# Kernel tuning notes

Hardware: AMD Instinct MI355X
Metric: run time of the kernel (lower is better)

Reference implementation:

```python
import math
import jax
import jax.numpy as jnp
from jax import lax

D_MODEL = 1024
BATCH = 8
SEQ = 4096
DEPTH = 4

GRID_W = 64
CTX_LEN = 256
N_EVEN = (DEPTH + 1) // 2
N_ODD = DEPTH // 2
EPS = 1e-6
NEG_INF = -1e30

MLA_HEADS = D_MODEL // 128
MLA_NOPE = 64
MLA_ROPE = 32
MLA_V = 64
MLA_QK = MLA_NOPE + MLA_ROPE
MLA_Q_RANK = 256
MLA_KV_RANK = 128
MLA_WIDTH = MLA_HEADS * MLA_V
MLA_SCALE = 1.0 / math.sqrt(MLA_QK)
ROPE_BASE = 10000.0
Q_BLOCK = 128

S5_CH = 16
S5_GROUPS = D_MODEL // 32
S5_WIDTH = S5_GROUPS * S5_CH
S5_STATE = 64
S5_DT_MIN = 0.001
S5_DT_MAX = 0.1

EV_S1 = MLA_Q_RANK
EV_S2 = EV_S1 + MLA_KV_RANK
EV_S3 = EV_S2 + MLA_ROPE
EV_S4 = EV_S3 + MLA_WIDTH
EV_S5 = EV_S4 + S5_WIDTH
EVEN_IN = EV_S5 + S5_WIDTH

NA_HEADS = D_MODEL // 64
NA_DH = 64
NA_WIDTH = NA_HEADS * NA_DH
NA_KH = 8
NA_KW = 16
NA_SCALE = 1.0 / math.sqrt(NA_DH)
ODD_IN = 4 * NA_WIDTH


def rmsnorm(x, g):
    xf = x.astype(jnp.float32)
    y = xf * lax.rsqrt(jnp.mean(xf * xf, axis=-1, keepdims=True) + EPS)
    return (y * g.astype(jnp.float32)).astype(x.dtype)


def softmax_f32(s):
    return jax.nn.softmax(s.astype(jnp.float32), axis=-1)


def axial_rope_tables(n_tok):
    t = jnp.arange(n_tok, dtype=jnp.int32)
    row = (t // GRID_W).astype(jnp.float32)
    col = (t % GRID_W).astype(jnp.float32)
    nf = MLA_ROPE // 4
    freqs = ROPE_BASE ** (-jnp.arange(nf, dtype=jnp.float32) / nf)
    ar = row[:, None] * freqs
    ac = col[:, None] * freqs
    cos = jnp.concatenate([jnp.cos(ar), jnp.cos(ar), jnp.cos(ac), jnp.cos(ac)], axis=-1)
    sin = jnp.concatenate([jnp.sin(ar), jnp.sin(ar), jnp.sin(ac), jnp.sin(ac)], axis=-1)
    return cos, sin


def apply_axial_rope(x, cos, sin):
    x4 = x.reshape(x.shape[:-1] + (2, 2, MLA_ROPE // 4))
    rot = jnp.stack([-x4[..., 1, :], x4[..., 0, :]], axis=-2).reshape(x.shape)
    return (x * cos + rot * sin).astype(x.dtype)


def mla_project(z, q_norm, kv_norm, w_uq, w_ukv):
    B, L, _ = z.shape
    q = (rmsnorm(z[..., :EV_S1], q_norm) @ w_uq).reshape(B, L, MLA_HEADS, MLA_QK)
    kv = (rmsnorm(z[..., EV_S1:EV_S2], kv_norm) @ w_ukv).reshape(B, L, MLA_HEADS, MLA_NOPE + MLA_V)
    k_rope = z[..., EV_S2:EV_S3]
    return q[..., :MLA_NOPE], q[..., MLA_NOPE:], kv[..., :MLA_NOPE], k_rope, kv[..., MLA_NOPE:]


def mla_scores(qn, qr, kn, kr):
    return (jnp.einsum('bqhd,bkhd->bhqk', qn, kn) + jnp.einsum('bqhr,bkr->bhqk', qr, kr)) * MLA_SCALE


def mla_latent_attention(qn, qr, kn_all, kr_all, v_all):
    B, L, H, _ = qn.shape
    nblk = L // Q_BLOCK
    qn_b = qn.reshape(B, nblk, Q_BLOCK, H, MLA_NOPE).transpose(1, 0, 2, 3, 4)
    qr_b = qr.reshape(B, nblk, Q_BLOCK, H, MLA_ROPE).transpose(1, 0, 2, 3, 4)

    def step(args):
        qn_i, qr_i = args
        p = softmax_f32(mla_scores(qn_i, qr_i, kn_all, kr_all)).astype(v_all.dtype)
        return jnp.einsum('bhqk,bkhd->bqhd', p, v_all)

    o = lax.map(step, (qn_b, qr_b))
    return o.transpose(1, 0, 2, 3, 4).reshape(B, L, MLA_WIDTH)


def s5_discretise(lam_re, lam_im, log_dt, b_re, b_im):
    dt = jnp.exp(log_dt)[:, None]
    lr = jnp.minimum(lam_re, -1e-4)
    li = lam_im
    mag = jnp.exp(lr * dt)
    lbr = mag * jnp.cos(li * dt)
    lbi = mag * jnp.sin(li * dt)
    den = lr * lr + li * li
    nr = lbr - 1.0
    k_re = (nr * lr + lbi * li) / den
    k_im = (lbi * lr - nr * li) / den
    bb_re = k_re[..., None] * b_re - k_im[..., None] * b_im
    bb_im = k_re[..., None] * b_im + k_im[..., None] * b_re
    return lbr, lbi, bb_re, bb_im


def _complex_affine_combine(e1, e2):
    a1r, a1i, b1r, b1i = e1
    a2r, a2i, b2r, b2i = e2
    return (a1r * a2r - a1i * a2i,
            a1r * a2i + a1i * a2r,
            a2r * b1r - a2i * b1i + b2r,
            a2r * b1i + a2i * b1r + b2i)


def s5_scan(u, lbr, lbi, bb_re, bb_im, h0):
    bu_re = jnp.einsum('blgh,gph->blgp', u, bb_re)
    bu_im = jnp.einsum('blgh,gph->blgp', u, bb_im)
    if h0 is not None:
        h0r, h0i = h0
        bu_re = bu_re.at[:, 0].add(lbr * h0r - lbi * h0i)
        bu_im = bu_im.at[:, 0].add(lbr * h0i + lbi * h0r)
    L = u.shape[1]
    a_re = jnp.broadcast_to(lbr[None, None], (1, L) + lbr.shape)
    a_im = jnp.broadcast_to(lbi[None, None], (1, L) + lbi.shape)
    _, _, x_re, x_im = lax.associative_scan(_complex_affine_combine, (a_re, a_im, bu_re, bu_im), axis=1)
    return x_re, x_im


def s5_readout(x_re, x_im, c_re, c_im):
    return jnp.einsum('blgp,ghp->blgh', x_re, c_re) - jnp.einsum('blgp,ghp->blgh', x_im, c_im)


def s5_bidirectional(u_lat, u_ctx, need_ctx, lam_re, lam_im, log_dt, b_re, b_im, c_re, c_im, d_skip):
    f32 = jnp.float32
    B, L, _ = u_lat.shape
    Lc = u_ctx.shape[1]
    ul = u_lat.astype(f32).reshape(B, L, S5_GROUPS, S5_CH)
    uc = u_ctx.astype(f32).reshape(B, Lc, S5_GROUPS, S5_CH)
    d = d_skip.astype(f32).reshape(S5_GROUPS, S5_CH)
    y_lat = ul * d
    y_ctx = uc * d
    for di in range(2):
        rev = di == 1
        lbr, lbi, bbr, bbi = s5_discretise(lam_re[di].astype(f32), lam_im[di].astype(f32),
                                           log_dt[di].astype(f32), b_re[di].astype(f32), b_im[di].astype(f32))
        ucd = jnp.flip(uc, axis=1) if rev else uc
        uld = jnp.flip(ul, axis=1) if rev else ul
        xc_re, xc_im = s5_scan(ucd, lbr, lbi, bbr, bbi, None)
        xl_re, xl_im = s5_scan(uld, lbr, lbi, bbr, bbi, (xc_re[:, -1], xc_im[:, -1]))
        cr = c_re[di].astype(f32)
        ci = c_im[di].astype(f32)
        yl = s5_readout(xl_re, xl_im, cr, ci)
        y_lat = y_lat + (jnp.flip(yl, axis=1) if rev else yl)
        if need_ctx:
            yc = s5_readout(xc_re, xc_im, cr, ci)
            y_ctx = y_ctx + (jnp.flip(yc, axis=1) if rev else yc)
    y_lat = y_lat.reshape(B, L, S5_WIDTH).astype(u_lat.dtype)
    y_ctx = y_ctx.reshape(B, Lc, S5_WIDTH).astype(u_ctx.dtype) if need_ctx else None
    return y_lat, y_ctx


def s5_glu(y, w_glu, b_glu):
    a = jax.nn.gelu(y) @ w_glu + b_glu
    return a[..., :S5_WIDTH] * jax.nn.sigmoid(a[..., S5_WIDTH:])


def even_mixer(h, hc, need_ctx, cos, sin, w_in, q_norm, kv_norm, w_uq, w_ukv,
               lam_re, lam_im, log_dt, b_re, b_im, c_re, c_im, d_skip, w_glu, b_glu, w_out):
    B, L, _ = h.shape
    Lc = hc.shape[1]
    z = h @ w_in
    zc = hc @ w_in
    qn, qr, kn, kr, v = mla_project(z, q_norm, kv_norm, w_uq, w_ukv)
    qn_c, qr_c, kn_c, kr_c, v_c = mla_project(zc, q_norm, kv_norm, w_uq, w_ukv)
    qr = apply_axial_rope(qr, cos[None, :, None, :], sin[None, :, None, :])
    kr = apply_axial_rope(kr, cos[None], sin[None])
    kn_all = jnp.concatenate([kn_c, kn], axis=1)
    kr_all = jnp.concatenate([kr_c, kr], axis=1)
    v_all = jnp.concatenate([v_c, v], axis=1)
    o_mla = mla_latent_attention(qn, qr, kn_all, kr_all, v_all)
    y_s5, y_s5_c = s5_bidirectional(z[..., EV_S4:EV_S5], zc[..., EV_S4:EV_S5], need_ctx,
                                    lam_re, lam_im, log_dt, b_re, b_im, c_re, c_im, d_skip)
    branch = jnp.concatenate([o_mla * jax.nn.silu(z[..., EV_S3:EV_S4]),
                              s5_glu(y_s5, w_glu, b_glu) * jax.nn.silu(z[..., EV_S5:])], axis=-1)
    out = branch @ w_out
    if not need_ctx:
        return out, None
    p_c = softmax_f32(mla_scores(qn_c, qr_c, kn_c, kr_c)).astype(v_c.dtype)
    o_c = jnp.einsum('bhqk,bkhd->bqhd', p_c, v_c).reshape(B, Lc, MLA_WIDTH)
    branch_c = jnp.concatenate([o_c * jax.nn.silu(zc[..., EV_S3:EV_S4]),
                                s5_glu(y_s5_c, w_glu, b_glu) * jax.nn.silu(zc[..., EV_S5:])], axis=-1)
    return out, branch_c @ w_out


def odd_mixer(h, hc, need_ctx, w_in, rpb, w_out):
    B, L, _ = h.shape
    Lc = hc.shape[1]
    rows = L // GRID_W
    kh = min(NA_KH, rows)
    nk = kh * GRID_W
    z = (h @ w_in).reshape(B, L, 4, NA_HEADS, NA_DH)
    q, k, v = z[:, :, 0], z[:, :, 1], z[:, :, 2]
    gate = z[:, :, 3].reshape(B, L, NA_WIDTH)
    zc = (hc @ w_in).reshape(B, Lc, 4, NA_HEADS, NA_DH)
    qc, kc, vc = zc[:, :, 0], zc[:, :, 1], zc[:, :, 2]
    gate_c = zc[:, :, 3].reshape(B, Lc, NA_WIDTH)

    qg = q.reshape(B, rows, GRID_W, NA_HEADS, NA_DH).transpose(1, 0, 2, 3, 4)
    kg = k.reshape(B, rows, GRID_W, NA_HEADS, NA_DH)
    vg = v.reshape(B, rows, GRID_W, NA_HEADS, NA_DH)
    col = jnp.arange(GRID_W, dtype=jnp.int32)
    cs = jnp.clip(col - NA_KW // 2, 0, GRID_W - NA_KW)
    col_mask = (col[None, :] >= cs[:, None]) & (col[None, :] < cs[:, None] + NA_KW)
    win_mask = jnp.tile(col_mask, (1, kh))
    dc_idx = jnp.clip(col[None, :] - col[:, None] + NA_KW - 1, 0, 2 * NA_KW - 2)

    def row_step(args):
        q_row, r = args
        rs = jnp.clip(r - kh // 2, 0, rows - kh)
        k_blk = lax.dynamic_slice_in_dim(kg, rs, kh, axis=1).reshape(B, nk, NA_HEADS, NA_DH)
        v_blk = lax.dynamic_slice_in_dim(vg, rs, kh, axis=1).reshape(B, nk, NA_HEADS, NA_DH)
        dr_idx = rs + jnp.arange(kh, dtype=jnp.int32) - r + NA_KH - 1
        bias = rpb[:, dr_idx][:, :, dc_idx]
        bias = bias.transpose(0, 2, 1, 3).reshape(NA_HEADS, GRID_W, nk)
        s_win = jnp.einsum('bqhd,bkhd->bhqk', q_row, k_blk) * NA_SCALE + bias
        s_win = jnp.where(win_mask, s_win.astype(jnp.float32), NEG_INF)
        s_ctx = (jnp.einsum('bqhd,bkhd->bhqk', q_row, kc) * NA_SCALE).astype(jnp.float32)
        p = softmax_f32(jnp.concatenate([s_win, s_ctx], axis=-1)).astype(v_blk.dtype)
        return (jnp.einsum('bhqk,bkhd->bqhd', p[..., :nk], v_blk)
                + jnp.einsum('bhqk,bkhd->bqhd', p[..., nk:], vc))

    o = lax.map(row_step, (qg, jnp.arange(rows, dtype=jnp.int32)))
# ... rest of the reference not shown
```

## Files before the change

### kernel.hip

```cpp
#include <hip/hip_runtime.h>
#include <hip/hip_cooperative_groups.h>
#include <cstdio>
#include <cstdint>
#include <cmath>
namespace cg = cooperative_groups;

#define LAS __attribute__((address_space(3)))
#define GASP __attribute__((address_space(1)))
template <class T> __device__ __forceinline__ T* gptr(const void* p) { return (T*)(GASP T*)(T*)p; }
typedef unsigned short bf16_t;
typedef short bf16x8 __attribute__((ext_vector_type(8)));
typedef float f32x4 __attribute__((ext_vector_type(4)));
typedef float f32x2 __attribute__((ext_vector_type(2)));
typedef unsigned u32x4 __attribute__((ext_vector_type(4)));
typedef unsigned u32x2 __attribute__((ext_vector_type(2)));

constexpr int DM = 1024, NB = 8, SEQ = 4096, CTXL = 256;
constexpr int MLAT = NB * SEQ, MCTX = NB * CTXL, MROWS = MLAT + MCTX;
constexpr int EVEN_IN = 1952, EVEN_INP = 2048;
constexpr int EV_S1 = 256, EV_S2 = 384, EV_S3 = 416, EV_S4 = 928, EV_S5 = 1440;
constexpr int NCH = 136, NCHP = 1280, NCHR = NB * NCH;
constexpr float EPS = 1e-6f;

constexpr size_t MiB = 1u << 20;
constexpr size_t WS_CTL = 0, WS_MOD = 1 * MiB, WS_BB = 2 * MiB + 256 * 1024, WS_POW = 3 * MiB, WS_KT = 5 * MiB, WS_BTA = 8 * MiB, WS_BTC = 16 * MiB;
constexpr size_t WS_WEVIN = 40 * MiB, WS_WUQ = 44 * MiB, WS_WUKV = 44 * MiB + 512 * 1024, WS_WGLU = 45 * MiB, WS_WEVOUT = 46 * MiB, WS_WNAIN = 48 * MiB, WS_WNAOUT = 56 * MiB;
constexpr size_t WS_XCTX = 58 * MiB, WS_HB = 66 * MiB, WS_Z = 134 * MiB;
constexpr size_t WS_GATE = 134 * MiB;
constexpr size_t WS_CQ = 202 * MiB, WS_CKV = 219 * MiB, WS_SSQQ = 228 * MiB, WS_SSQKV = 229 * MiB, WS_KR = 230 * MiB, WS_S = 233 * MiB;
constexpr size_t WS_UX = 289 * MiB, WS_Q0 = 350 * MiB, WS_KV0 = 402 * MiB;
constexpr size_t WS_G2 = 254 * MiB;
constexpr size_t WS_VT = 406 * MiB;
constexpr size_t WS_SSQ = 498 * MiB;
constexpr size_t WS_SHW = 501 * MiB;
constexpr size_t WS_END = 502 * MiB;

struct Args { const float* in[27]; float* out; unsigned char* ws; };
typedef const __attribute__((address_space(4))) Args* KArgs;
__device__ __forceinline__ KArgs klaunder(KArgs a) { asm volatile("" : "+s"(a)); return a; }
__device__ __forceinline__ unsigned char* WSP(KArgs a) { return (unsigned char*)(GASP unsigned char*)a->ws; }
__device__ __forceinline__ const float* INP(KArgs a, int k) { return (const float*)(GASP const float*)a->in[k]; }
__device__ __forceinline__ float* OUTP(KArgs a) { return (float*)(GASP float*)a->out; }

__device__ __forceinline__ float bf2f(bf16_t v) { return __uint_as_float(((unsigned)v) << 16); }
__device__ __forceinline__ unsigned f2bf(float f) { unsigned u = __float_as_uint(f); return (u + 0x7fffu + ((u >> 16) & 1u)) >> 16; }
__device__ __forceinline__ unsigned pk2(float lo, float hi) { return f2bf(lo) | (f2bf(hi) << 16); }
__device__ __forceinline__ float lo16(unsigned w) { return __uint_as_float(w << 16); }
__device__ __forceinline__ float hi16(unsigned w) { return __uint_as_float(w & 0xffff0000u); }
__device__ __forceinline__ float wave_sum(float v) {
#pragma unroll
    for (int o = 1; o < 64; o <<= 1) v += __shfl_xor(v, o);
    return v;
}
__device__ __forceinline__ float silu_f(float v) { return v / (1.f + expf(-v)); }
__device__ __forceinline__ float gelu_tanh_f(float v) { const float u = 0.7978845608028654f * (v + 0.044715f * v * v * v); return v * (1.f - __builtin_amdgcn_rcpf(1.f + __expf(2.f * u))); }

namespace pg8 {
constexpr int BM = 256, BK = 64, HALF = 128, HTB = HALF * BK * 2, STAGE_BYTES = 8 * HTB, NXCD = 8, WGM = 8;
__host__ __device__ __forceinline__ int lds_byte(int r, int c) { const int st = (r >> 4) * 2 + (c >> 5), rr = r & 15, cc = c & 31, ob = rr * 64 + cc * 2; return st * 1024 + (ob ^ (((ob >> 9) & 1) << 5)); }
__host__ __device__ __forceinline__ void stage_rc(int b, int& R, int& C) { const int st = b / 1024, sb = b % 1024, swz = sb ^ (((sb >> 9) & 1) << 5); R = (st >> 1) * 16 + swz / 64; C = (st & 1) * 32 + (swz % 64) / 2; }
__host__ __device__ __forceinline__ int perm32(int rho) { const int n = rho >> 4, i = rho & 15; return 8 * (i >> 2) + 4 * n + (i & 3); }

struct Unit { int pm, pn; };
struct GD { const bf16_t* A; const bf16_t* Bt; bf16_t* O; int lda, K, ldc, nM, nN, mode, split_cols, vtb, ek; const void* p1; const void* p2; int ldb; const void* p3; const void* p4; const void* p5; int i1; };

// ... 116 lines not shown
                    rstdv[ai][m] = ((ek == 3) ? 0.14724444f : 1.0f) / sqrtf(((s4[0] + s4[1]) + (s4[2] + s4[3])) * invw + EPS); }
#pragma unroll
            for (int ai = 0; ai < 2; ++ai)
#pragma unroll
                for (int m = 0; m < 4; ++m) { const int row = row0 + ai * HALF + m * 16;
                    const float rstd = rstdv[ai][m];
                    const bool lat = row < MLAT; const int t = row & 4095;
#pragma unroll
                    for (int bj = 0; bj < 2; ++bj) { const int c0 = c00 + bj * HALF; f32x4 v0 = acc[ai][bj][m][0] * rstd, v1 = acc[ai][bj][m][1] * rstd;
                        if (ek == 3) { const int d0 = c0 % 96; const bool rope = lat && (d0 >= 64); const int r0 = d0 - 64;
                            float vv[8] = {v0[0], v0[1], v0[2], v0[3], v1[0], v1[1], v1[2], v1[3]}, pv[8];
#pragma unroll
                            for (int e = 0; e < 8; ++e) pv[e] = __shfl_xor(vv[e], 16);
                            if (rope) { const float pos = (float)((r0 >> 4) ? (t & 63) : (t >> 6)); const bool hf = (r0 >> 3) & 1;
#pragma unroll
                                for (int e = 0; e < 8; ++e) { const float ang = pos * exp2f(-(float)e * (13.287712379549449f / 8.f)); const float sn = __sinf(ang), cs = __cosf(ang);
                                    vv[e] = hf ? (vv[e] * cs + pv[e] * sn) : (vv[e] * cs - pv[e] * sn); }
                                v0 = (f32x4){vv[0], vv[1], vv[2], vv[3]}; v1 = (f32x4){vv[4], vv[5], vv[6], vv[7]}; } }
                        u32x4 w; w.x = cvt_pk_bf16(v0[0], v0[1]); w.y = cvt_pk_bf16(v0[2], v0[3]); w.z = cvt_pk_bf16(v1[0], v1[1]); w.w = cvt_pk_bf16(v1[2], v1[3]);
                        *(u32x4*)(O + (size_t)row * ldc + c0) = w; } }
            return;
        }
        if (ek == 8) {
            const int l = i1 & 7; float* Xl = gptr<float>(xl_); float* Xc = gptr<float>(xc_); const float* xol_ = gptr<const float>(p1); const float* xoc_ = gptr<const float>(p2);
            const int bi = (u.pm < 128) ? (u.pm >> 4) : 8;
            const float* modl = gptr<const float>(p3) + (size_t)(l * 9 + bi) * 3072; const float* modn = gptr<const float>(p3) + (size_t)((l + 1) * 9 + bi) * 3072;
            const float* gam = p4 ? gptr<const float>(p4) : nullptr; float* ssq = gptr<float>(p5);
            const int c0 = u.pn * BM + wc * 32 + 8 * fq;
            f32x4 gt[2][2], gm[2][2];
#pragma unroll
            for (int bj = 0; bj < 2; ++bj)
#pragma unroll
                for (int n = 0; n < 2; ++n) { const int c = c0 + bj * HALF + 4 * n; gt[bj][n] = *(const f32x4*)(modl + 2048 + c);
                    if (gam) { const f32x4 g4 = *(const f32x4*)(gam + c), s4 = *(const f32x4*)(modn + 1024 + c); gm[bj][n] = g4 * (s4 + 1.0f); } else gm[bj][n] = (f32x4){0.f, 0.f, 0.f, 0.f}; }
#pragma unroll
            for (int ai = 0; ai < 2; ++ai)
#pragma unroll
              for (int mh = 0; mh < 2; ++mh) {
                f32x4 xpre[2][2][2];
#pragma unroll
                for (int mm = 0; mm < 2; ++mm) { const int row = row0 + ai * HALF + (2 * mh + mm) * 16; const bool lat = row < MLAT;
                    const float* xo = (lat ? xol_ : xoc_) + (lat ? (size_t)row * 1024 : (size_t)(row - MLAT) * 1024);
#pragma unroll
                    for (int bj = 0; bj < 2; ++bj)
#pragma unroll
                        for (int n = 0; n < 2; ++n) xpre[mm][bj][n] = *(const f32x4*)(xo + c0 + bj * HALF + 4 * n); }
#pragma unroll
                for (int mm = 0; mm < 2; ++mm) { const int m = 2 * mh + mm; const int row = row0 + ai * HALF + m * 16; const bool lat = row < MLAT;
                    const size_t ro = lat ? (size_t)row * 1024 : (size_t)(row - MLAT) * 1024;
                    float* xw = (lat ? Xl : Xc) + ro;
                    float ss = 0.f;
#pragma unroll
                    for (int bj = 0; bj < 2; ++bj) { f32x4 xn[2];
#pragma unroll
                        for (int n = 0; n < 2; ++n) { const int c = c0 + bj * HALF + 4 * n; const f32x4 xv = xpre[mm][bj][n]; xn[n] = xv + gt[bj][n] * acc[ai][bj][m][n];
                            *(f32x4*)(xw + c) = xn[n]; ss += (xn[n][0] * xn[n][0] + xn[n][1] * xn[n][1]) + (xn[n][2] * xn[n][2] + xn[n][3] * xn[n][3]); }
                        if (gam) { const f32x4 a0 = xn[0] * gm[bj][0], a1 = xn[1] * gm[bj][1];
                            u32x4 w; w.x = cvt_pk_bf16(a0[0], a0[1]); w.y = cvt_pk_bf16(a0[2], a0[3]); w.z = cvt_pk_bf16(a1[0], a1[1]); w.w = cvt_pk_bf16(a1[2], a1[3]);
                            *(u32x4*)(O + (size_t)row * ldc + c0 + bj * HALF) = w; } }
                    ss += __shfl_xor(ss, 16); ss += __shfl_xor(ss, 32);
                    if (fq == 0) ssq[(size_t)row * 16 + u.pn * 4 + wc] = ss; }
            }
            return;
        }
        if (split_cols) { const int t = colt / split_cols; colt -= t * split_cols; }
        const int col0 = colt + wc * 32 + 8 * fq;
        if (ek == 9) {
            const int bi = (u.pm < 128) ? (u.pm >> 4) : 8;
            const float* shw = (const float*)p2 + (size_t)bi * 4096 + col0; const float* ssq = gptr<const float>(p1);
            f32x4 sw[2][2];
#pragma unroll
            for (int bj = 0; bj < 2; ++bj) { sw[bj][0] = *(const f32x4*)(shw + bj * HALF); sw[bj][1] = *(const f32x4*)(shw + bj * HALF + 4); }
            float rsv[2][4];
#pragma unroll
            for (int ai = 0; ai < 2; ++ai)
#pragma unroll
                for (int m = 0; m < 4; ++m) { const f32x4 s0 = *((const f32x4*)(ssq + (size_t)(row0 + ai * HALF + m * 16) * 16) + fq);
                    float tot = (s0[0] + s0[1]) + (s0[2] + s0[3]); tot += __shfl_xor(tot, 16); tot += __shfl_xor(tot, 32);
                    rsv[ai][m] = 1.0f / sqrtf(tot * (1.f / 1024.f) + EPS); }
#pragma unroll
// ... 395 lines not shown
            if (tt == s) {
                const f32x4* k1 = (const f32x4*)(KT + ((((size_t)(g * 2 + 1) * 32) * 16 + h) * 16 + h0)); const f32x4 b0 = k1[0], b1 = k1[1];
                v[0] += b0[0]; v[1] += b0[1]; v[2] += b0[2]; v[3] += b0[3]; v[4] += b1[0]; v[5] += b1[1]; v[6] += b1[2]; v[7] += b1[3];
                const float dk = dsk[g * 16 + h];
#pragma unroll
                for (int j = 0; j < 8; ++j) if (h0 + j == h) v[j] += dk; }
        } else {
            const int cc = (c8 - 64) * 8, di = cc >> 7, ri = (cc >> 6) & 1, p0 = cc & 63;
            const int dg = di * 32 + g, tau = di ? 32 - tt : tt + 1;
            const f32x4* pw4 = (const f32x4*)(POW + ((size_t)dg * 33 + tau) * 64 + p0);
            const f32x4* cr4 = (const f32x4*)(c_re + ((size_t)dg * 16 + h) * 64 + p0); const f32x4* ci4 = (const f32x4*)(c_im + ((size_t)dg * 16 + h) * 64 + p0);
            const f32x4 w0 = pw4[0], w1 = pw4[1], w2 = pw4[2], w3 = pw4[3], r0 = cr4[0], r1 = cr4[1], i0 = ci4[0], i1 = ci4[1];
            const float wx[8] = {w0[0], w0[2], w1[0], w1[2], w2[0], w2[2], w3[0], w3[2]}, wy[8] = {w0[1], w0[3], w1[1], w1[3], w2[1], w2[3], w3[1], w3[3]};
            const float crv[8] = {r0[0], r0[1], r0[2], r0[3], r1[0], r1[1], r1[2], r1[3]}, civ[8] = {i0[0], i0[1], i0[2], i0[3], i1[0], i1[1], i1[2], i1[3]};
#pragma unroll
            for (int j = 0; j < 8; ++j) v[j] = ri ? -(crv[j] * wy[j] + civ[j] * wx[j]) : (crv[j] * wx[j] - civ[j] * wy[j]);
        }
        *(u32x4*)(BTC + ((size_t)(g * 512 + row)) * 768 + c8 * 8) = (u32x4){pk2(v[0], v[1]), pk2(v[2], v[3]), pk2(v[4], v[5]), pk2(v[6], v[7])};
    }
}

__device__ __forceinline__ void phase_rn0(KArgs a0, const Fr& F0) {
    const Fr F = launder(F0); const KArgs a = klaunder(a0);
    const float* MOD = (const float*)(WSP(a) + WS_MOD); bf16_t* H = (bf16_t*)(WSP(a) + WS_HB); float* SSQ = (float*)(WSP(a) + WS_SSQ);
    const float* gam = INP(a, 6);
    for (int row = F.gw; row < MROWS; row += F.NGW) {
        const bool lat = row < MLAT; const int bi = lat ? (row >> 12) : 8;
        const float* xo = lat ? INP(a, 0) + (size_t)row * 1024 : INP(a, 2) + (size_t)(row - MLAT) * 1024;
        const float* md = MOD + (size_t)bi * 3072;
        f32x4 v[4]; float ss = 0.f;
#pragma unroll
        for (int j = 0; j < 4; ++j) { v[j] = ((const f32x4*)xo)[F.lane + 64 * j]; ss += (v[j].x * v[j].x + v[j].y * v[j].y) + (v[j].z * v[j].z + v[j].w * v[j].w); }
        ss = wave_sum(ss);
        u32x2* hrow = (u32x2*)(H + (size_t)row * 1024);
#pragma unroll
        for (int j = 0; j < 4; ++j) { const f32x4 g4 = ((const f32x4*)gam)[F.lane + 64 * j], s4 = ((const f32x4*)(md + 1024))[F.lane + 64 * j];
            hrow[F.lane + 64 * j] = (u32x2){pk2(v[j].x * g4.x * (1.f + s4.x), v[j].y * g4.y * (1.f + s4.y)), pk2(v[j].z * g4.z * (1.f + s4.z), v[j].w * g4.w * (1.f + s4.w))}; }
        if (F.lane < 16) SSQ[(size_t)row * 16 + F.lane] = (F.lane == 0) ? ss : 0.f;
    }
}
__device__ __forceinline__ void phase_shw(KArgs a0, const Fr& F0) {
    const Fr F = launder(F0); const KArgs a = klaunder(a0);
    LAS float* sc = (LAS float*)F.lds; LAS float* red = sc + 9 * 1024;
    const float* MOD = (const float*)(WSP(a) + WS_MOD); float* SHW = (float*)(WSP(a) + WS_SHW);
    for (int item = blockIdx.x; item < 190; item += gridDim.x) {
        int l, cch; if (item < 31) { l = 0; cch = item; } else if (item < 95) { l = 1; cch = item - 31; } else if (item < 126) { l = 2; cch = item - 95; } else { l = 3; cch = item - 126; }
        const int N = (l & 1) ? 4096 : EVEN_IN; const float* W = (l & 1) ? INP(a, 24) + (size_t)(l >> 1) * 1024 * 4096 : INP(a, 8) + (size_t)(l >> 1) * 1024 * EVEN_IN;
        __syncthreads();
        for (int t = F.tid; t < 9 * 1024; t += NTHR) sc[t] = MOD[(size_t)(l * 9 + (t >> 10)) * 3072 + (t & 1023)];
        __syncthreads();
        const int col = cch * 64 + F.lane; const bool ok = col < N; const float* Wc = W + (ok ? col : 0);
        float acc[9];
#pragma unroll
        for (int r = 0; r < 9; ++r) acc[r] = 0.f;
        const int k0 = F.wave * 128;
#pragma unroll 16
        for (int k = k0; k < k0 + 128; ++k) { const float w = Wc[(size_t)k * N];
#pragma unroll
            for (int r = 0; r < 9; ++r) acc[r] += sc[r * 1024 + k] * w; }
#pragma unroll
        for (int r = 0; r < 9; ++r) red[(F.wave * 9 + r) * 64 + F.lane] = acc[r];
        __syncthreads();
        for (int t = F.tid; t < 576; t += NTHR) { const int r = t >> 6, ln = t & 63; float s = 0.f;
#pragma unroll
            for (int w = 0; w < 8; ++w) s += red[(w * 9 + r) * 64 + ln];
            if (cch * 64 + ln < N) SHW[(size_t)(l * 9 + r) * 4096 + cch * 64 + ln] = s; }
    }
    __syncthreads();
}
__device__ __forceinline__ void phase_final(KArgs a0, const Fr& F0) {
    const Fr F = launder(F0); const KArgs a = klaunder(a0);
    const float* gam = INP(a, 7);
    for (int rp = F.gw; rp < MLAT / 2; rp += F.NGW) {
        float* xr0 = OUTP(a) + (size_t)(2 * rp) * 1024; float* xr1 = xr0 + 1024;
        f32x4 v[4], w[4]; float s0 = 0.f, s1 = 0.f;
#pragma unroll
        for (int j = 0; j < 4; ++j) { v[j] = ((const f32x4*)xr0)[F.lane + 64 * j]; w[j] = ((const f32x4*)xr1)[F.lane + 64 * j]; }
#pragma unroll
        for (int j = 0; j < 4; ++j) { s0 += (v[j].x * v[j].x + v[j].y * v[j].y) + (v[j].z * v[j].z + v[j].w * v[j].w); s1 += (w[j].x * w[j].x + w[j].y * w[j].y) + (w[j].z * w[j].z + w[j].w * w[j].w); }
        const float r0 = 1.0f / sqrtf(wave_sum(s0) * (1.f / 1024.f) + EPS), r1 = 1.0f / sqrtf(wave_sum(s1) * (1.f / 1024.f) + EPS);
#pragma unroll
        for (int j = 0; j < 4; ++j) { const f32x4 g4 = ((const f32x4*)gam)[F.lane + 64 * j];
            ((f32x4*)xr0)[F.lane + 64 * j] = (f32x4){v[j].x * r0 * g4.x, v[j].y * r0 * g4.y, v[j].z * r0 * g4.z, v[j].w * r0 * g4.w};
            ((f32x4*)xr1)[F.lane + 64 * j] = (f32x4){w[j].x * r1 * g4.x, w[j].y * r1 * g4.y, w[j].z * r1 * g4.z, w[j].w * r1 * g4.w}; }
    }
}

__device__ __forceinline__ void chunk_of_row(int row, int& R, int& s) {
    if (row < MLAT) { const int b = row >> 12, t = row & 4095; R = b * NCH + 8 + (t >> 5); s = t & 31; }
    else { const int r = row - MLAT, b = r >> 8, t = r & 255; R = b * NCH + (t >> 5); s = t & 31; }
}

__device__ __forceinline__ void phase_e2b(KArgs a0, const Fr& F0) {
    const Fr F = launder(F0); const KArgs a = klaunder(a0);
    const bf16_t* S = (const bf16_t*)(WSP(a) + WS_S); bf16_t* UX = (bf16_t*)(WSP(a) + WS_UX); const f32x2* POW = (const f32x2*)(WSP(a) + WS_POW);
    LAS bf16_t* T = (LAS bf16_t*)F.lds;
    for (int rep = 0; rep < PROBE_CARRY; ++rep)
    for (int it = blockIdx.x; it < NB * 32; it += gridDim.x) {
        const int b = it >> 5, g = it & 31;
        const size_t row0 = (size_t)g * NCHP + b * NCH;
        __syncthreads();
        { const u32x4* src4 = (const u32x4*)(S + row0 * 256); LAS u32x4* t4 = (LAS u32x4*)T;
          for (int t = F.tid; t < NCH * 32; t += NTHR) t4[t] = src4[t]; }
        __syncthreads();
        if (F.tid < 128) {
            const int di = F.tid >> 6, p = F.tid & 63;
            const f32x2 lt = POW[((size_t)(di * 32 + g) * 33 + 32) * 64 + p];
// ... 381 lines not shown
#undef ROT
#undef PKW
#undef PAF
#undef VFR
#undef PIN
#undef MX3
#undef GAPA
#undef GAPM
#undef EX
#undef GAPB
#undef VRD
#undef KRD
#undef MF32
#undef STEP
#undef ENDW
}
#undef SBAR
#undef WAIT_BAR
}

template <int FAKE> __device__ __forceinline__ void phase_mla(KArgs a0, const Fr& F0) {
    const Fr F = launder(F0); const KArgs a = klaunder(a0);
    const bf16_t* Q0 = (const bf16_t*)(WSP(a) + WS_Q0); const bf16_t* KV0 = (const bf16_t*)(WSP(a) + WS_KV0); const bf16_t* KR = (const bf16_t*)(WSP(a) + WS_KR);
    const bf16_t* Z = (const bf16_t*)(WSP(a) + WS_GATE); bf16_t* BR = (bf16_t*)(WSP(a) + WS_HB);
    const int vcu = (gridDim.x % 8 == 0) ? ((int)blockIdx.x % 8) * ((int)gridDim.x / 8) + (int)blockIdx.x / 8 : (int)blockIdx.x;
    for (int u = vcu; u < 1024 + 64; u += gridDim.x) {
        __syncthreads();
        if (u < 1024) { const int bh = u >> 4, qb = u & 15, b = bh >> 3, h = bh & 7; if (MLA_V2 && FAKE == 0) mla2::unit<11>(Q0, KV0, KR, Z, BR, b * 4096 + qb * 256, b, h, 4352, F.lds); else mla::unit<FAKE>(Q0, KV0, KR, Z, BR, b * 4096 + qb * 256, b, h, 4352, (char*)F.lds); }
        else { const int bh = u - 1024, b = bh >> 3, h = bh & 7; if (MLA_V2 && FAKE == 0) mla2::unit<11>(Q0, KV0, KR, Z, BR, MLAT + b * 256, b, h, 256, F.lds); else mla::unit<FAKE>(Q0, KV0, KR, Z, BR, MLAT + b * 256, b, h, 256, (char*)F.lds); }
    }
    __syncthreads();
}

namespace na {
using f32x16 = __attribute__((ext_vector_type(16))) float;
constexpr float C1 = 0.125f * 1.4426950408889634f, L2E = 1.4426950408889634f, THR2 = 11.5f;
__device__ __forceinline__ int crow(int r, int hi) { return (r & 3) + 8 * (r >> 2) + 4 * hi; }
__device__ __forceinline__ unsigned cvtpk(float lo, float hi) { unsigned r; asm volatile("v_cvt_pk_bf16_f32 %0, %1, %2" : "=v"(r) : "v"(lo), "v"(hi)); return r; }
constexpr int RING_OFF = 0, SLOT = 16384, NSLOT = 4, TAB_OFF = 69632, WSF_OFF = 73728, STG_OFF = 81920;
template <int FAKE> __device__ __forceinline__ void item(bf16_t* __restrict__ Z, const bf16_t* __restrict__ VT, LAS unsigned char* lds, int b, int h, bool lat, int q4) {
  int tid_ = threadIdx.x; asm volatile("" : "+v"(tid_));
  const int tid = tid_, lane = tid & 63, r32 = lane & 31, hi = lane >> 5, wid = __builtin_amdgcn_readfirstlane(tid >> 6);
  const LAS float* tab = (const LAS float*)(lds + TAB_OFF); LAS float* wsf = (LAS float*)(lds + WSF_OFF) + wid * 64;
  const int rp = 2 * q4 + (wid >> 2), ct = wid & 3;
  int rq = 0, cq = 0, qtok;
  if (lat) { rq = 2 * rp + (r32 >> 4); cq = 16 * ct + (r32 & 15); qtok = b * 4096 + rq * 64 + cq; } else qtok = MLAT + b * 256 + 32 * wid + r32;
  int rs0 = 2 * rp - 4; rs0 = rs0 < 0 ? 0 : (rs0 > 56 ? 56 : rs0);
// ... 130 lines not shown
    const KArgs a_k = (KArgs)__builtin_amdgcn_kernarg_segment_ptr(); const KArgs a = a_k;
    extern __shared__ __attribute__((aligned(16))) unsigned char lds_raw[];
    cg::grid_group grid = cg::this_grid();
    Fr F; F.lds = (LAS unsigned char*)lds_raw; F.tid = threadIdx.x; F.lane = F.tid & 63; F.wave = __builtin_amdgcn_readfirstlane(F.tid >> 6);
    F.gw = blockIdx.x * NWAVES + F.wave; F.NGW = gridDim.x * NWAVES; F.gt = blockIdx.x * NTHR + F.tid; F.NGT = gridDim.x * NTHR;
    unsigned char* ws = WSP(klaunder(a));
    volatile LAS unsigned* bst = (volatile LAS unsigned*)(F.lds + LDS_BYTES - 64);
    if (F.tid < 16) bst[F.tid] = 0u;
    __syncthreads();
    const unsigned xcc_x = xcd_barrier_post((unsigned*)(ws + WS_CTL) + 4096, bst).x;
#define GSYNC() do { XcdBarrier xb_; xb_.bar = (unsigned*)(WSP(klaunder(a_k)) + WS_CTL) + 4096; { unsigned x_ = xcc_x; asm volatile("" : "+s"(x_)); xb_.x = x_; } xb_.st = (volatile LAS unsigned*)(F.lds + LDS_BYTES - 64); xcd_barrier(xb_); } while (0)
    for (int rep = 0; rep < PROBE_PRO; ++rep) { phase_mod(a, F); phase_s5_setup(a, F, 0); }
    { u32x4* ux = (u32x4*)(ws + WS_UX);
      for (int t = F.gt; t < 32 * (NCHP - NCHR) * 96; t += F.NGT) { const int g = t / ((NCHP - NCHR) * 96), rem = t % ((NCHP - NCHR) * 96); ux[((size_t)(g * NCHP + NCHR)) * 96 + rem] = (u32x4){0u, 0u, 0u, 0u}; } }
    grid.sync();
    for (int rep = 0; rep < PROBE_PRO; ++rep) { phase_weights(a, F, 0); __syncthreads();
    for (int rep2 = 0; rep2 < PROBE_S5; ++rep2) phase_s5_kt(a, F, 0);
    phase_shw(a, F);
    phase_rn0(a, F); }
    GSYNC();
    for (int l = 0; l < 4; ++l) {
        const int i = l >> 1;
        const KArgs a = klaunder(a_k); unsigned char* ws = WSP(a);
        float* Xctx = (float*)(ws + WS_XCTX);
        const float* MODp = (const float*)(ws + WS_MOD); const float* SSQp = (const float*)(ws + WS_SSQ);
        const float* SHWl = (const float*)(ws + WS_SHW) + (size_t)l * 9 * 4096;
        const float* xol = (l == 0) ? INP(a, 0) : (const float*)OUTP(a); const float* xoc = (l == 0) ? INP(a, 2) : (const float*)Xctx;
        const float* gnext = (l < 3) ? INP(a, 6) + (l + 1) * 1024 : nullptr;
        if (l < 3) for (int rep = 0; rep < PROBE_WGT; ++rep) { phase_weights(a, F, l + 1); if (((l + 1) & 1) == 0) phase_s5_setup(a, F, (l + 1) >> 1); __syncthreads(); }
        if ((l & 1) == 0) {
            if (l == 0) for (int rep = 0; rep < PROBE_S5; ++rep) phase_s5_tables(a, F, i);
            { pg8::GD g{(const bf16_t*)(ws + WS_HB), (const bf16_t*)(ws + WS_WEVIN), nullptr, 1024, 1024, EVEN_INP, MROWS / 256, EVEN_INP / 256, 0, 0, 0, 1, SSQp, SHWl, 0, (const void*)ws}; run_gemm(F, g, nullptr, nullptr, 0); }
            GSYNC();
            phase_krope(a, F);
            for (int j = 0; j < 3; ++j) {
                pg8::GD g;
                if (j == 0) g = pg8::GD{(const bf16_t*)(ws + WS_CQ), (const bf16_t*)(ws + WS_WUQ), (bf16_t*)(ws + WS_Q0), 256, 256, 768, MROWS / 256, 3, 0, 0, 0, 3, (const void*)(ws + WS_SSQQ), (const void*)ws, 0, (const void*)ws, (const void*)ws, (const void*)ws, 256};
                else if (j == 1) g = pg8::GD{(const bf16_t*)(ws + WS_CKV), (const bf16_t*)(ws + WS_WUKV), (bf16_t*)(ws + WS_KV0), 128, 128, 1024, MROWS / 256, 4, 0, 0, 0, 4, (const void*)(ws + WS_SSQKV), (const void*)ws, 0, (const void*)ws, (const void*)ws, (const void*)ws, 128};
                else g = pg8::GD{(const bf16_t*)(ws + WS_UX), (const bf16_t*)(ws + WS_BTA), (bf16_t*)(ws + WS_S), 768, 512, 256, 160, 1, 1, 256, 0, 0, (const void*)ws, (const void*)ws, 0, (const void*)ws, (const void*)ws, (const void*)ws, 0};
                run_gemm(F, g, nullptr, nullptr, 1 + j, (j == 0) ? 0 : (j == 1 ? 152 : 96));
            }
            GSYNC();
            phase_e2b(a, F);
            GSYNC();
            { pg8::GD g{(const bf16_t*)(ws + WS_UX), (const bf16_t*)(ws + WS_BTC), (bf16_t*)(ws + WS_G2), 768, 768, 512, 160, 2, 2, 512, 0, 6, nullptr, nullptr}; run_gemm(F, g, nullptr, nullptr, 4); }
#if PROBE_MLAFAKE
            phase_mla<PROBE_MLAFAKE>(a, F);
#endif
            for (int rep = 0; rep < PROBE_MLA; ++rep) phase_mla<0>(a, F);
            GSYNC();
            { pg8::GD g{(const bf16_t*)(ws + WS_G2), (const bf16_t*)(ws + WS_WGLU), (bf16_t*)(ws + WS_HB) + 512, 512, 512, 1024, MROWS / 256, 4, 0, 0, 0, 7, (const void*)(INP(a, 22) + i * 1024), (const void*)((const bf16_t*)(ws + WS_GATE) + 512), 0, nullptr, nullptr, nullptr, 1024}; run_gemm(F, g, nullptr, nullptr, 5); }
            GSYNC();
            { pg8::GD g{(const bf16_t*)(ws + WS_HB), (const bf16_t*)(ws + WS_WEVOUT), (bf16_t*)(ws + WS_Z) + 2048, 1024, 1024, 4096, MROWS / 256, 4, 0, 0, 0, 8, xol, xoc, 0, MODp, gnext, (void*)(ws + WS_SSQ), l}; run_gemm(F, g, OUTP(a), Xctx); }
            GSYNC();
        } else {
            for (int j = 0; j < 3; ++j) {
                pg8::GD g;
                if (j == 0) g = pg8::GD{(const bf16_t*)(ws + WS_Z) + 2048, (const bf16_t*)(ws + WS_WNAIN), (bf16_t*)(ws + WS_Z), 4096, 1024, 4096, MROWS / 256, 8, 0, 0, 0, 9, SSQp, SHWl, 0, (const void*)ws, (const void*)ws, (const void*)ws, 1024};
                else if (j == 1) g = pg8::GD{(const bf16_t*)(ws + WS_Z) + 2048, (const bf16_t*)(ws + WS_WNAIN) + (size_t)3072 * 1024, (bf16_t*)(ws + WS_Z) + 3072, 4096, 1024, 4096, MROWS / 256, 4, 0, 0, 0, 9, SSQp, SHWl + 3072, 0, (const void*)ws, (const void*)ws, (const void*)ws, 0};
                else g = pg8::GD{(const bf16_t*)(ws + WS_WNAIN) + (size_t)2048 * 1024, (const bf16_t*)(ws + WS_Z) + 2048, (bf16_t*)(ws + WS_VT), 1024, 1024, 1024, 4, MROWS / 256, 0, 0, 1, 10, SSQp, SHWl + 2048, 4096, (const void*)ws, (const void*)ws, (const void*)ws, 0};
                run_gemm(F, g, nullptr, nullptr, 7 + j, (j == 0) ? 0 : (j == 1 ? 64 : 96));
            }
            GSYNC();
            if (l == 1) for (int rep = 0; rep < PROBE_S5; ++rep) phase_s5_kt(a, F, 1);
#if PROBE_NAFAKE
            phase_na<PROBE_NAFAKE>(a, F, i, l < 3);
#endif
            for (int rep = 0; rep < PROBE_NA; ++rep) phase_na<0>(a, F, i, l < 3);
            GSYNC();
            if (l == 1) for (int rep = 0; rep < PROBE_S5; ++rep) phase_s5_tables(a, F, 1);
            { pg8::GD g{(const bf16_t*)(ws + WS_Z) + 2048, (const bf16_t*)(ws + WS_WNAOUT), (bf16_t*)(ws + WS_HB), 4096, 1024, 1024, (l < 3) ? MROWS / 256 : MLAT / 256, 4, 0, 0, 0, 8, xol, xoc, 0, MODp, gnext, (void*)(ws + WS_SSQ), l}; run_gemm(F, g, OUTP(a), Xctx); }
            GSYNC();
        }
    }
    phase_final(a, F);
}

extern "C" void kernel_launch(void* const* d_in, const int* in_sizes, int n_in, void* d_out, int out_size, void* d_ws, size_t ws_size, hipStream_t stream) {
    static int grid = 0;
    if (grid == 0) {
        if (n_in != 27 || ws_size < WS_END) { fprintf(stderr, "kernel_launch: unexpected n_in %d / ws_size %zu\n", n_in, ws_size); grid = -1; return; }
        int dev = 0, cus = 0, per_cu = 0;
        hipGetDevice(&dev);
        hipDeviceGetAttribute(&cus, hipDeviceAttributeMultiprocessorCount, dev);
        hipFuncSetAttribute((const void*)mega_fwd, hipFuncAttributeMaxDynamicSharedMemorySize, LDS_BYTES);
        hipOccupancyMaxActiveBlocksPerMultiprocessor(&per_cu, (const void*)mega_fwd, NTHR, LDS_BYTES);
        if (per_cu < 1) { fprintf(stderr, "kernel_launch: occupancy query says %d blocks per CU\n", per_cu); per_cu = 1; }
        grid = cus * 1;
        (void)hipGetLastError();
    }
    if (grid < 0) return;
    (void)hipMemsetAsync((char*)d_ws + WS_CTL, 0, 64 * 1024, stream);
    Args a{};
    for (int i = 0; i < 27; ++i) a.in[i] = (const float*)d_in[i];
// ... 6 lines not shown
```

Measured before the change: 3.560 ms.

## Keep residual stream in bf16 workspace and reuse output buffer as scratch

```diff
diff --git a/kernel.hip b/kernel.hip
--- a/kernel.hip
+++ b/kernel.hip
@@ -25,7 +25,7 @@
 constexpr size_t MiB = 1u << 20;
 constexpr size_t WS_CTL = 0, WS_MOD = 1 * MiB, WS_BB = 2 * MiB + 256 * 1024, WS_POW = 3 * MiB, WS_KT = 5 * MiB, WS_BTA = 8 * MiB, WS_BTC = 16 * MiB;
 constexpr size_t WS_WEVIN = 40 * MiB, WS_WUQ = 44 * MiB, WS_WUKV = 44 * MiB + 512 * 1024, WS_WGLU = 45 * MiB, WS_WEVOUT = 46 * MiB, WS_WNAIN = 48 * MiB, WS_WNAOUT = 56 * MiB;
-constexpr size_t WS_XCTX = 58 * MiB, WS_HB = 66 * MiB, WS_Z = 134 * MiB;
+constexpr size_t WS_XB = 66 * MiB, WS_Z = 134 * MiB;
 constexpr size_t WS_GATE = 134 * MiB;
 constexpr size_t WS_CQ = 202 * MiB, WS_CKV = 219 * MiB, WS_SSQQ = 228 * MiB, WS_SSQKV = 229 * MiB, WS_KR = 230 * MiB, WS_S = 233 * MiB;
 constexpr size_t WS_UX = 289 * MiB, WS_Q0 = 350 * MiB, WS_KV0 = 402 * MiB;
@@ -41,6 +41,7 @@
 __device__ __forceinline__ unsigned char* WSP(KArgs a) { return (unsigned char*)(GASP unsigned char*)a->ws; }
 __device__ __forceinline__ const float* INP(KArgs a, int k) { return (const float*)(GASP const float*)a->in[k]; }
 __device__ __forceinline__ float* OUTP(KArgs a) { return (float*)(GASP float*)a->out; }
+__device__ __forceinline__ unsigned char* HBP(KArgs a) { return (unsigned char*)(GASP unsigned char*)a->out; }
 
 __device__ __forceinline__ float bf2f(bf16_t v) { return __uint_as_float(((unsigned)v) << 16); }
 __device__ __forceinline__ unsigned f2bf(float f) { unsigned u = __float_as_uint(f); return (u + 0x7fffu + ((u >> 16) & 1u)) >> 16; }
@@ -203,7 +204,7 @@
             return;
         }
         if (ek == 8) {
-            const int l = i1 & 7; float* Xl = gptr<float>(xl_); float* Xc = gptr<float>(xc_); const float* xol_ = gptr<const float>(p1); const float* xoc_ = gptr<const float>(p2);
+            const int l = i1 & 7; bf16_t* XB = gptr<bf16_t>(xl_);
             const int bi = (u.pm < 128) ? (u.pm >> 4) : 8;
             const float* modl = gptr<const float>(p3) + (size_t)(l * 9 + bi) * 3072; const float* modn = gptr<const float>(p3) + (size_t)((l + 1) * 9 + bi) * 3072;
             const float* gam = p4 ? gptr<const float>(p4) : nullptr; float* ssq = gptr<float>(p5);
@@ -218,25 +219,22 @@
             for (int ai = 0; ai < 2; ++ai)
 #pragma unroll
               for (int mh = 0; mh < 2; ++mh) {
-                f32x4 xpre[2][2][2];
-#pragma unroll
-                for (int mm = 0; mm < 2; ++mm) { const int row = row0 + ai * HALF + (2 * mh + mm) * 16; const bool lat = row < MLAT;
-                    const float* xo = (lat ? xol_ : xoc_) + (lat ? (size_t)row * 1024 : (size_t)(row - MLAT) * 1024);
-#pragma unroll
-                    for (int bj = 0; bj < 2; ++bj)
-#pragma unroll
-                        for (int n = 0; n < 2; ++n) xpre[mm][bj][n] = *(const f32x4*)(xo + c0 + bj * HALF + 4 * n); }
-#pragma unroll
-                for (int mm = 0; mm < 2; ++mm) { const int m = 2 * mh + mm; const int row = row0 + ai * HALF + m * 16; const bool lat = row < MLAT;
-                    const size_t ro = lat ? (size_t)row * 1024 : (size_t)(row - MLAT) * 1024;
-                    float* xw = (lat ? Xl : Xc) + ro;
+                u32x4 xpre[2][2];
+#pragma unroll
+                for (int mm = 0; mm < 2; ++mm)
+#pragma unroll
+                    for (int bj = 0; bj < 2; ++bj) xpre[mm][bj] = *(const u32x4*)(XB + (size_t)(row0 + ai * HALF + (2 * mh + mm) * 16) * 1024 + c0 + bj * HALF);
+#pragma unroll
+                for (int mm = 0; mm < 2; ++mm) { const int m = 2 * mh + mm; const int row = row0 + ai * HALF + m * 16;
                     float ss = 0.f;
 #pragma unroll
-                    for (int bj = 0; bj < 2; ++bj) { f32x4 xn[2];
-#pragma unroll
-                        for (int n = 0; n < 2; ++n) { const int c = c0 + bj * HALF + 4 * n; const f32x4 xv = xpre[mm][bj][n]; xn[n] = xv + gt[bj][n] * acc[ai][bj][m][n];
-                            *(f32x4*)(xw + c) = xn[n]; ss += (xn[n][0] * xn[n][0] + xn[n][1] * xn[n][1]) + (xn[n][2] * xn[n][2] + xn[n][3] * xn[n][3]); }
-                        if (gam) { const f32x4 a0 = xn[0] * gm[bj][0], a1 = xn[1] * gm[bj][1];
+                    for (int bj = 0; bj < 2; ++bj) { const u32x4 xv = xpre[mm][bj];
+                        const f32x4 xn0 = (f32x4){lo16(xv.x), hi16(xv.x), lo16(xv.y), hi16(xv.y)} + gt[bj][0] * acc[ai][bj][m][0];
+                        const f32x4 xn1 = (f32x4){lo16(xv.z), hi16(xv.z), lo16(xv.w), hi16(xv.w)} + gt[bj][1] * acc[ai][bj][m][1];
+                        u32x4 xw; xw.x = cvt_pk_bf16(xn0[0], xn0[1]); xw.y = cvt_pk_bf16(xn0[2], xn0[3]); xw.z = cvt_pk_bf16(xn1[0], xn1[1]); xw.w = cvt_pk_bf16(xn1[2], xn1[3]);
+                        *(u32x4*)(XB + (size_t)row * 1024 + c0 + bj * HALF) = xw;
+                        ss += ((xn0[0] * xn0[0] + xn0[1] * xn0[1]) + (xn0[2] * xn0[2] + xn0[3] * xn0[3])) + ((xn1[0] * xn1[0] + xn1[1] * xn1[1]) + (xn1[2] * xn1[2] + xn1[3] * xn1[3]));
+                        if (gam) { const f32x4 a0 = xn0 * gm[bj][0], a1 = xn1 * gm[bj][1];
                             u32x4 w; w.x = cvt_pk_bf16(a0[0], a0[1]); w.y = cvt_pk_bf16(a0[2], a0[3]); w.z = cvt_pk_bf16(a1[0], a1[1]); w.w = cvt_pk_bf16(a1[2], a1[3]);
                             *(u32x4*)(O + (size_t)row * ldc + c0 + bj * HALF) = w; } }
                     ss += __shfl_xor(ss, 16); ss += __shfl_xor(ss, 32);
@@ -678,7 +676,7 @@
 
 __device__ __forceinline__ void phase_rn0(KArgs a0, const Fr& F0) {
     const Fr F = launder(F0); const KArgs a = klaunder(a0);
-    const float* MOD = (const float*)(WSP(a) + WS_MOD); bf16_t* H = (bf16_t*)(WSP(a) + WS_HB); float* SSQ = (float*)(WSP(a) + WS_SSQ);
+    const float* MOD = (const float*)(WSP(a) + WS_MOD); bf16_t* H = (bf16_t*)HBP(a); float* SSQ = (float*)(WSP(a) + WS_SSQ);
     const float* gam = INP(a, 6);
     for (int row = F.gw; row < MROWS; row += F.NGW) {
         const bool lat = row < MLAT; const int bi = lat ? (row >> 12) : 8;
@@ -688,7 +686,9 @@
 #pragma unroll
         for (int j = 0; j < 4; ++j) { v[j] = ((const f32x4*)xo)[F.lane + 64 * j]; ss += (v[j].x * v[j].x + v[j].y * v[j].y) + (v[j].z * v[j].z + v[j].w * v[j].w); }
         ss = wave_sum(ss);
-        u32x2* hrow = (u32x2*)(H + (size_t)row * 1024);
+        u32x2* hrow = (u32x2*)(H + (size_t)row * 1024); u32x2* xbrow = (u32x2*)((bf16_t*)(WSP(a) + WS_XB) + (size_t)row * 1024);
+#pragma unroll
+        for (int j = 0; j < 4; ++j) xbrow[F.lane + 64 * j] = (u32x2){pk2(v[j].x, v[j].y), pk2(v[j].z, v[j].w)};
 #pragma unroll
         for (int j = 0; j < 4; ++j) { const f32x4 g4 = ((const f32x4*)gam)[F.lane + 64 * j], s4 = ((const f32x4*)(md + 1024))[F.lane + 64 * j];
             hrow[F.lane + 64 * j] = (u32x2){pk2(v[j].x * g4.x * (1.f + s4.x), v[j].y * g4.y * (1.f + s4.y)), pk2(v[j].z * g4.z * (1.f + s4.z), v[j].w * g4.w * (1.f + s4.w))}; }
@@ -726,19 +726,28 @@
 }
 __device__ __forceinline__ void phase_final(KArgs a0, const Fr& F0) {
     const Fr F = launder(F0); const KArgs a = klaunder(a0);
-    const float* gam = INP(a, 7);
+    const float* gam = INP(a, 7); const bf16_t* XB = (const bf16_t*)(WSP(a) + WS_XB);
     for (int rp = F.gw; rp < MLAT / 2; rp += F.NGW) {
-        float* xr0 = OUTP(a) + (size_t)(2 * rp) * 1024; float* xr1 = xr0 + 1024;
-        f32x4 v[4], w[4]; float s0 = 0.f, s1 = 0.f;
-#pragma unroll
-        for (int j = 0; j < 4; ++j) { v[j] = ((const f32x4*)xr0)[F.lane + 64 * j]; w[j] = ((const f32x4*)xr1)[F.lane + 64 * j]; }
-#pragma unroll
-        for (int j = 0; j < 4; ++j) { s0 += (v[j].x * v[j].x + v[j].y * v[j].y) + (v[j].z * v[j].z + v[j].w * v[j].w); s1 += (w[j].x * w[j].x + w[j].y * w[j].y) + (w[j].z * w[j].z + w[j].w * w[j].w); }
+        const bf16_t* xr0 = XB + (size_t)(2 * rp) * 1024; const bf16_t* xr1 = xr0 + 1024; float* o0 = OUTP(a) + (size_t)(2 * rp) * 1024; float* o1 = o0 + 1024;
+        u32x4 v[2], w[2]; float s0 = 0.f, s1 = 0.f;
+#pragma unroll
+        for (int j = 0; j < 2; ++j) { v[j] = ((const u32x4*)xr0)[F.lane + 64 * j]; w[j] = ((const u32x4*)xr1)[F.lane + 64 * j]; }
+        f32x4 fv[2][2], fw[2][2];
+#pragma unroll
+        for (int j = 0; j < 2; ++j) { fv[j][0] = (f32x4){lo16(v[j].x), hi16(v[j].x), lo16(v[j].y), hi16(v[j].y)}; fv[j][1] = (f32x4){lo16(v[j].z), hi16(v[j].z), lo16(v[j].w), hi16(v[j].w)};
+            fw[j][0] = (f32x4){lo16(w[j].x), hi16(w[j].x), lo16(w[j].y), hi16(w[j].y)}; fw[j][1] = (f32x4){lo16(w[j].z), hi16(w[j].z), lo16(w[j].w), hi16(w[j].w)}; }
+#pragma unroll
+        for (int j = 0; j < 2; ++j)
+#pragma unroll
+            for (int h = 0; h < 2; ++h) { s0 += (fv[j][h].x * fv[j][h].x + fv[j][h].y * fv[j][h].y) + (fv[j][h].z * fv[j][h].z + fv[j][h].w * fv[j][h].w);
+                s1 += (fw[j][h].x * fw[j][h].x + fw[j][h].y * fw[j][h].y) + (fw[j][h].z * fw[j][h].z + fw[j][h].w * fw[j][h].w); }
         const float r0 = 1.0f / sqrtf(wave_sum(s0) * (1.f / 1024.f) + EPS), r1 = 1.0f / sqrtf(wave_sum(s1) * (1.f / 1024.f) + EPS);
 #pragma unroll
-        for (int j = 0; j < 4; ++j) { const f32x4 g4 = ((const f32x4*)gam)[F.lane + 64 * j];
-            ((f32x4*)xr0)[F.lane + 64 * j] = (f32x4){v[j].x * r0 * g4.x, v[j].y * r0 * g4.y, v[j].z * r0 * g4.z, v[j].w * r0 * g4.w};
-            ((f32x4*)xr1)[F.lane + 64 * j] = (f32x4){w[j].x * r1 * g4.x, w[j].y * r1 * g4.y, w[j].z * r1 * g4.z, w[j].w * r1 * g4.w}; }
+        for (int j = 0; j < 2; ++j)
+#pragma unroll
+            for (int h = 0; h < 2; ++h) { const int q = 2 * (F.lane + 64 * j) + h; const f32x4 g4 = ((const f32x4*)gam)[q];
+                ((f32x4*)o0)[q] = (f32x4){fv[j][h].x * r0 * g4.x, fv[j][h].y * r0 * g4.y, fv[j][h].z * r0 * g4.z, fv[j][h].w * r0 * g4.w};
+                ((f32x4*)o1)[q] = (f32x4){fw[j][h].x * r1 * g4.x, fw[j][h].y * r1 * g4.y, fw[j][h].z * r1 * g4.z, fw[j][h].w * r1 * g4.w}; }
     }
 }
 
@@ -1166,7 +1175,7 @@
 template <int FAKE> __device__ __forceinline__ void phase_mla(KArgs a0, const Fr& F0) {
     const Fr F = launder(F0); const KArgs a = klaunder(a0);
     const bf16_t* Q0 = (const bf16_t*)(WSP(a) + WS_Q0); const bf16_t* KV0 = (const bf16_t*)(WSP(a) + WS_KV0); const bf16_t* KR = (const bf16_t*)(WSP(a) + WS_KR);
-    const bf16_t* Z = (const bf16_t*)(WSP(a) + WS_GATE); bf16_t* BR = (bf16_t*)(WSP(a) + WS_HB);
+    const bf16_t* Z = (const bf16_t*)(WSP(a) + WS_GATE); bf16_t* BR = (bf16_t*)HBP(a);
     const int vcu = (gridDim.x % 8 == 0) ? ((int)blockIdx.x % 8) * ((int)gridDim.x / 8) + (int)blockIdx.x / 8 : (int)blockIdx.x;
     for (int u = vcu; u < 1024 + 64; u += gridDim.x) {
         __syncthreads();
@@ -1343,15 +1352,13 @@
     for (int l = 0; l < 4; ++l) {
         const int i = l >> 1;
         const KArgs a = klaunder(a_k); unsigned char* ws = WSP(a);
-        float* Xctx = (float*)(ws + WS_XCTX);
         const float* MODp = (const float*)(ws + WS_MOD); const float* SSQp = (const float*)(ws + WS_SSQ);
         const float* SHWl = (const float*)(ws + WS_SHW) + (size_t)l * 9 * 4096;
-        const float* xol = (l == 0) ? INP(a, 0) : (const float*)OUTP(a); const float* xoc = (l == 0) ? INP(a, 2) : (const float*)Xctx;
         const float* gnext = (l < 3) ? INP(a, 6) + (l + 1) * 1024 : nullptr;
         if (l < 3) for (int rep = 0; rep < PROBE_WGT; ++rep) { phase_weights(a, F, l + 1); if (((l + 1) & 1) == 0) phase_s5_setup(a, F, (l + 1) >> 1); __syncthreads(); }
         if ((l & 1) == 0) {
             if (l == 0) for (int rep = 0; rep < PROBE_S5; ++rep) phase_s5_tables(a, F, i);
-            { pg8::GD g{(const bf16_t*)(ws + WS_HB), (const bf16_t*)(ws + WS_WEVIN), nullptr, 1024, 1024, EVEN_INP, MROWS / 256, EVEN_INP / 256, 0, 0, 0, 1, SSQp, SHWl, 0, (const void*)ws}; run_gemm(F, g, nullptr, nullptr, 0); }
+            { pg8::GD g{(const bf16_t*)HBP(a), (const bf16_t*)(ws + WS_WEVIN), nullptr, 1024, 1024, EVEN_INP, MROWS / 256, EVEN_INP / 256, 0, 0, 0, 1, SSQp, SHWl, 0, (const void*)ws}; run_gemm(F, g, nullptr, nullptr, 0); }
             GSYNC();
             phase_krope(a, F);
             for (int j = 0; j < 3; ++j) {
@@ -1370,9 +1377,9 @@
 #endif
             for (int rep = 0; rep < PROBE_MLA; ++rep) phase_mla<0>(a, F);
             GSYNC();
-            { pg8::GD g{(const bf16_t*)(ws + WS_G2), (const bf16_t*)(ws + WS_WGLU), (bf16_t*)(ws + WS_HB) + 512, 512, 512, 1024, MROWS / 256, 4, 0, 0, 0, 7, (const void*)(INP(a, 22) + i * 1024), (const void*)((const bf16_t*)(ws + WS_GATE) + 512), 0, nullptr, nullptr, nullptr, 1024}; run_gemm(F, g, nullptr, nullptr, 5); }
+            { pg8::GD g{(const bf16_t*)(ws + WS_G2), (const bf16_t*)(ws + WS_WGLU), (bf16_t*)HBP(a) + 512, 512, 512, 1024, MROWS / 256, 4, 0, 0, 0, 7, (const void*)(INP(a, 22) + i * 1024), (const void*)((const bf16_t*)(ws + WS_GATE) + 512), 0, nullptr, nullptr, nullptr, 1024}; run_gemm(F, g, nullptr, nullptr, 5); }
             GSYNC();
-            { pg8::GD g{(const bf16_t*)(ws + WS_HB), (const bf16_t*)(ws + WS_WEVOUT), (bf16_t*)(ws + WS_Z) + 2048, 1024, 1024, 4096, MROWS / 256, 4, 0, 0, 0, 8, xol, xoc, 0, MODp, gnext, (void*)(ws + WS_SSQ), l}; run_gemm(F, g, OUTP(a), Xctx); }
+            { pg8::GD g{(const bf16_t*)HBP(a), (const bf16_t*)(ws + WS_WEVOUT), (bf16_t*)(ws + WS_Z) + 2048, 1024, 1024, 4096, MROWS / 256, 4, 0, 0, 0, 8, (const void*)ws, (const void*)ws, 0, MODp, gnext, (void*)(ws + WS_SSQ), l}; run_gemm(F, g, (void*)(ws + WS_XB), nullptr); }
             GSYNC();
         } else {
             for (int j = 0; j < 3; ++j) {
@@ -1390,7 +1397,7 @@
             for (int rep = 0; rep < PROBE_NA; ++rep) phase_na<0>(a, F, i, l < 3);
             GSYNC();
             if (l == 1) for (int rep = 0; rep < PROBE_S5; ++rep) phase_s5_tables(a, F, 1);
-            { pg8::GD g{(const bf16_t*)(ws + WS_Z) + 2048, (const bf16_t*)(ws + WS_WNAOUT), (bf16_t*)(ws + WS_HB), 4096, 1024, 1024, (l < 3) ? MROWS / 256 : MLAT / 256, 4, 0, 0, 0, 8, xol, xoc, 0, MODp, gnext, (void*)(ws + WS_SSQ), l}; run_gemm(F, g, OUTP(a), Xctx); }
+            { pg8::GD g{(const bf16_t*)(ws + WS_Z) + 2048, (const bf16_t*)(ws + WS_WNAOUT), (bf16_t*)HBP(a), 4096, 1024, 1024, (l < 3) ? MROWS / 256 : MLAT / 256, 4, 0, 0, 0, 8, (const void*)ws, (const void*)ws, 0, MODp, gnext, (void*)(ws + WS_SSQ), l}; run_gemm(F, g, (void*)(ws + WS_XB), nullptr); }
             GSYNC();
         }
     }
```

Result: no change. 3.516 ms (-1.2%).
